# Kernel optimization log

Hardware: AMD Instinct MI355X
Metric: run time of the kernel (lower is better)

## Reference

```python
"""Hybrid decoder trunk: 4 layers, each with parallel head groups (Hymba-style).

Per layer l (residual stream h: (B, S, D)):
  u = RMSNorm(h)
  z = u @ W_in[l]                     one combined projection, columns partitioned:
    HGRN2 group : q, f, i, g          (4 x 1024)
    GLA group   : q, k (2 x 512), v, r (2 x 1024), low-rank gate code (16)
  HGRN2 (8 heads, key=value dim 128): f = lb_l + (1-lb_l) sigmoid(zf),
      S_t = diag(f_t) S_{t-1} + (1-f_t) i_t^T, o_t = S_t^T q_t, per-head RMSNorm, * silu(g)
  GLA (4 heads, dk 128, dv 256): causal short conv + silu on q,k,v,
      alpha_t = sigmoid(code_t W_a + b)^(1/16), S_t = diag(alpha_t) S_{t-1} + k_t v_t^T,
      o_t = S_t^T q_t, per-head RMSNorm, * silu(r)
  h += concat(hgrn2, gla) @ W_out[l]
  h += relu(RMSNorm(h) @ W_up)^2 @ W_down
  h += sigmoid(RMSNorm(h) @ W_pg) * (p[l] @ W_pp)
Output RMSNorm(h).
Inputs: x (B,S,D), p (DEPTH,B,S,256), stacked per-layer weights, shared lower-bound logits.
Output: (B, S, D).
"""
import jax, jax.numpy as jnp
from jax import lax

D_MODEL = 2048
BATCH = 1
SEQ = 16384
DEPTH = 4

PLE_DIM = 256
D_FF = 4 * D_MODEL
MIX_WIDTH = D_MODEL
HG_WIDTH = MIX_WIDTH // 2
HG_HEAD_DIM = 128
HG_HEADS = HG_WIDTH // HG_HEAD_DIM
GLA_WIDTH = MIX_WIDTH - HG_WIDTH
GLA_HEADS = 4
GLA_DV = GLA_WIDTH // GLA_HEADS
GLA_DK = GLA_DV // 2
GLA_KEY_WIDTH = GLA_HEADS * GLA_DK
GLA_GATE_RANK = 16
GLA_GATE_NORM = 16.0
CONV_WIDTH = 4
CHUNK = 64
EPS = 1e-6

SPLIT_POINTS = (
    HG_WIDTH,
    2 * HG_WIDTH,
    3 * HG_WIDTH,
    4 * HG_WIDTH,
    4 * HG_WIDTH + GLA_KEY_WIDTH,
    4 * HG_WIDTH + 2 * GLA_KEY_WIDTH,
    4 * HG_WIDTH + 2 * GLA_KEY_WIDTH + GLA_WIDTH,
    4 * HG_WIDTH + 2 * GLA_KEY_WIDTH + 2 * GLA_WIDTH,
)
IN_WIDTH = 4 * HG_WIDTH + 2 * GLA_KEY_WIDTH + 2 * GLA_WIDTH + GLA_GATE_RANK
CONV_CH = 2 * GLA_KEY_WIDTH + GLA_WIDTH


def rmsnorm(x, g):
    xf = x.astype(jnp.float32)
    y = xf * lax.rsqrt(jnp.mean(xf * xf, axis=-1, keepdims=True) + EPS)
    return (y * g.astype(jnp.float32)).astype(x.dtype)


def head_rmsnorm(o, g):
    B, S, H, dv = o.shape
    y = o * lax.rsqrt(jnp.mean(o * o, axis=-1, keepdims=True) + EPS)
    return (y * g.astype(jnp.float32).reshape(H, dv)).reshape(B, S, H * dv)


def causal_short_conv(x, w):
    S = x.shape[1]
    xp = jnp.pad(x, ((0, 0), (CONV_WIDTH - 1, 0), (0, 0)))
    return sum(xp[:, j:j + S] * w[j] for j in range(CONV_WIDTH))


def chunked_gated_recurrence(q, k, v, log_a):
    """S_t = diag(a_t) S_{t-1} + k_t v_t^T ; o_t = S_t^T q_t, in chunkwise form.
    q, k, log_a: (B,S,H,dk); v: (B,S,H,dv). Returns (B,S,H,dv) float32."""
    B, S, H, dk = q.shape
    dv = v.shape[-1]
    n = S // CHUNK

    def to_chunks(t):
        return t.astype(jnp.float32).reshape(B, n, CHUNK, H, t.shape[-1]).transpose(1, 0, 3, 2, 4)

    qc, kc, vc, ac = to_chunks(q), to_chunks(k), to_chunks(v), to_chunks(log_a)
    causal = jnp.tril(jnp.ones((CHUNK, CHUNK), dtype=bool))[:, :, None]

    def step(state, inp):
        qi, ki, vi, ai = inp
        b = jnp.cumsum(ai, axis=2)
        diff = b[:, :, :, None, :] - b[:, :, None, :, :]
        decay = jnp.exp(jnp.where(causal, diff, -jnp.inf))
        scores = jnp.einsum('bhtc,bhsc,bhtsc->bhts', qi, ki, decay)
        o_intra = jnp.einsum('bhts,bhsv->bhtv', scores, vi)
        o_inter = jnp.einsum('bhtc,bhcv->bhtv', qi * jnp.exp(b), state)
        b_last = b[:, :, -1:, :]
        k_dec = ki * jnp.exp(b_last - b)
        new_state = jnp.exp(b_last[:, :, 0, :])[..., None] * state + jnp.einsum('bhsc,bhsv->bhcv', k_dec, vi)
        return new_state, o_intra + o_inter

    state0 = jnp.zeros((B, H, dk, dv), jnp.float32)
    _, o = lax.scan(step, state0, (qc, kc, vc, ac))
    return o.transpose(1, 0, 3, 2, 4).reshape(B, S, H, dv)


def setup_inputs(seed: int = 0) -> dict:
    key = jax.random.key(seed)
    ks = jax.random.split(key, 24)
    f32 = jnp.float32

    def nrm(k, shape, scale):
        return jax.random.normal(k, shape, f32) * scale

    def gain(k, shape):
        return 1.0 + 0.02 * jax.random.normal(k, shape, f32)

    return {
        "x": nrm(ks[0], (BATCH, SEQ, D_MODEL), 1.0),
        "p": nrm(ks[1], (DEPTH, BATCH, SEQ, PLE_DIM), 1.0),
        "g_mix": gain(ks[2], (DEPTH, D_MODEL)),
        "w_in": nrm(ks[3], (DEPTH, D_MODEL, IN_WIDTH), D_MODEL ** -0.5),
        "lb_logits": nrm(ks[4], (DEPTH, HG_WIDTH), 1.0),
        "g_hg_norm": gain(ks[5], (DEPTH, HG_WIDTH)),
        "conv_w": nrm(ks[6], (DEPTH, CONV_WIDTH, CONV_CH), CONV_WIDTH ** -0.5),
        "w_gla_gate": nrm(ks[7], (DEPTH, GLA_GATE_RANK, GLA_KEY_WIDTH), GLA_GATE_RANK ** -0.5),
        "b_gla_gate": nrm(ks[8], (DEPTH, GLA_KEY_WIDTH), 0.1),
        "g_gla_norm": gain(ks[9], (DEPTH, GLA_WIDTH)),
        "w_out": nrm(ks[10], (DEPTH, MIX_WIDTH, D_MODEL), MIX_WIDTH ** -0.5),
        "g_mlp": gain(ks[11], (DEPTH, D_MODEL)),
        "w_up": nrm(ks[12], (DEPTH, D_MODEL, D_FF), D_MODEL ** -0.5),
        "w_down": nrm(ks[13], (DEPTH, D_FF, D_MODEL), D_FF ** -0.5),
        "g_ple": gain(ks[14], (DEPTH, D_MODEL)),
        "w_pg": nrm(ks[15], (DEPTH, D_MODEL, D_MODEL), D_MODEL ** -0.5),
        "w_pp": nrm(ks[16], (DEPTH, PLE_DIM, D_MODEL), PLE_DIM ** -0.5),
        "g_final": gain(ks[17], (D_MODEL,)),
    }


def reference(x, p, g_mix, w_in, lb_logits, g_hg_norm, conv_w, w_gla_gate, b_gla_gate,
              g_gla_norm, w_out, g_mlp, w_up, w_down, g_ple, w_pg, w_pp, g_final):
    f32 = jnp.float32
    B, S, _ = x.shape
    lb_cum = jnp.cumsum(jax.nn.softmax(lb_logits.astype(f32), axis=0), axis=0)
    h = x
    for l in range(DEPTH):
        u = rmsnorm(h, g_mix[l])
        z = u @ w_in[l]
        hq, hf, hi, hg, gq, gk, gv, gr, ga = jnp.split(z, SPLIT_POINTS, axis=-1)

        lb = lb_cum[l] - lb_cum[0]
        log_f = jnp.logaddexp(jnp.log(lb), jnp.log1p(-lb) + jax.nn.log_sigmoid(hf.astype(f32)))
        k_h = -jnp.expm1(log_f)
        hs = (B, S, HG_HEADS, HG_HEAD_DIM)
        o_h = chunked_gated_recurrence(hq.reshape(hs), k_h.reshape(hs), hi.reshape(hs), log_f.reshape(hs))
        y_h = head_rmsnorm(o_h, g_hg_norm[l]) * jax.nn.silu(hg.astype(f32))

        qkv = jax.nn.silu(causal_short_conv(jnp.concatenate([gq, gk, gv], axis=-1), conv_w[l]))
        cq, ck, cv = jnp.split(qkv, (GLA_KEY_WIDTH, 2 * GLA_KEY_WIDTH), axis=-1)
        log_alpha = jax.nn.log_sigmoid((ga @ w_gla_gate[l] + b_gla_gate[l]).astype(f32)) / GLA_GATE_NORM
        ks_ = (B, S, GLA_HEADS, GLA_DK)
        o_g = chunked_gated_recurrence((cq * GLA_DK ** -0.5).reshape(ks_), ck.reshape(ks_),
                                       cv.reshape(B, S, GLA_HEADS, GLA_DV), log_alpha.reshape(ks_))
        y_g = head_rmsnorm(o_g, g_gla_norm[l]) * jax.nn.silu(gr.astype(f32))

        y = jnp.concatenate([y_h, y_g], axis=-1).astype(h.dtype)
        h = h + y @ w_out[l]

        m = rmsnorm(h, g_mlp[l]) @ w_up[l]
        h = h + jnp.square(jax.nn.relu(m)) @ w_down[l]

        gate = jax.nn.sigmoid(rmsnorm(h, g_ple[l]) @ w_pg[l])
        h = h + gate * (p[l] @ w_pp[l])
    return rmsnorm(h, g_final)
```

## Files before the change

kernel.hip:

```cpp
#include <hip/hip_runtime.h>
#include <cstdio>
#include <cstdint>

#ifndef PROBE_GEMM
#define PROBE_GEMM 0
#endif
#ifndef PROBE_MIX
#define PROBE_MIX 0
#endif
#ifndef PROBE_BAR
#define PROBE_BAR 0
#endif
#ifndef PROBE_SCAN
#define PROBE_SCAN 0
#endif
#ifndef PROBE_GEMMR
#define PROBE_GEMMR 0
#endif
#ifndef PROBE_PRO
#define PROBE_PRO 0
#endif
#ifndef PROBE_G5
#define PROBE_G5 0
#endif
// ... 293 lines not shown
constexpr size_t WS_HBA = 20 * MiB, WS_HBB = 84 * MiB;
constexpr size_t WS_W = 148 * MiB, W_LAYER = 110 * MiB;
constexpr size_t WO_IN = 0, WO_OUT = 28 * MiB, WO_UP = 36 * MiB, WO_DN = 68 * MiB, WO_PG = 100 * MiB, WO_PP = 108 * MiB, WO_GA = 109 * MiB;
constexpr size_t WS_UNION = 588 * MiB;
constexpr size_t UO_Z = 0, UO_OBUF = 224 * MiB, UO_S = 224 * MiB, UO_SSUP = 352 * MiB, UO_A = 0, UO_PP = 256 * MiB, UO_H8 = 320 * MiB  ;
constexpr size_t WS_END = 972 * MiB;

constexpr int CW_BAR = 4096;

constexpr int RING_OFF = 0, RING_BYTES = 131072;
constexpr int LDS_BYTES = 163840;
constexpr int RTAB_OFF = RING_BYTES;
constexpr int LDSCTL_BYTES = 1024, LDSCTL_OFF = LDS_BYTES - LDSCTL_BYTES, MISC_OFF = LDSCTL_OFF + 320;

#define GAS __attribute__((address_space(1)))
#define LAS __attribute__((address_space(3)))
typedef unsigned short bf16;
typedef unsigned v4u __attribute__((ext_vector_type(4)));
typedef unsigned v2u __attribute__((ext_vector_type(2)));
typedef float f32x4 __attribute__((ext_vector_type(4)));
typedef GAS unsigned gu32;
#define LDS_WAIT() asm volatile("s_waitcnt lgkmcnt(0)" ::: "memory")
#define VM_WAIT() asm volatile("s_waitcnt vmcnt(0)" ::: "memory")
__device__ __forceinline__ unsigned f2bf(float f) { unsigned u = __builtin_bit_cast(unsigned, f); return (u + 0x7fffu + ((u >> 16) & 1u)) >> 16; }
__device__ __forceinline__ unsigned pk2(float lo, float hi) { return f2bf(lo) | (f2bf(hi) << 16); }
__device__ __forceinline__ float bf2f(bf16 b) { return __uint_as_float(((unsigned)b) << 16); }

#define XB_TMO      128
#define XB_XCNT(j)  (256  + 64 * (j))
#define XB_XSUB(j)  (1280 + 64 * (j))
#define XB_XGEN(j)  (2304 + 64 * (j))
#define XB_TOP      3328
#define XB_TOPGEN   3392
#define XCD_BAR_WORDS 3456
#define XB_SPIN_CAP (1u << 20)
__device__ __forceinline__ unsigned xb_ld(unsigned* p)              { return __hip_atomic_load(p, __ATOMIC_RELAXED, __HIP_MEMORY_SCOPE_AGENT); }
__device__ __forceinline__ unsigned xb_add(unsigned* p, unsigned v) { return __hip_atomic_fetch_add(p, v, __ATOMIC_RELAXED, __HIP_MEMORY_SCOPE_AGENT); }
__device__ __forceinline__ unsigned xb_xcc_id() { return (unsigned)__builtin_amdgcn_s_getreg((3 << 11) | 20) & 0xFu; }
#define XB_SPIN(cond, bar) do { unsigned _sp = 0; while (cond) { __builtin_amdgcn_s_sleep(1); \
    if ((++_sp & 255u) == 0u) { if (xb_ld(&(bar)[XB_TMO])) break; if (_sp > XB_SPIN_CAP) { atomicAdd(&(bar)[XB_TMO], 1u); break; } } } } while (0)
struct XcdBarrier { unsigned* bar; unsigned x; volatile LAS unsigned* st; };
__device__ __forceinline__ XcdBarrier xcd_barrier_post(unsigned* bar, volatile LAS unsigned* st) {
    XcdBarrier b; b.bar = bar; b.x = xb_xcc_id(); b.st = st;
    if (threadIdx.x == 0) (void)xb_add(&bar[XB_XCNT(b.x)], 1u);
    return b;
}
__device__ __forceinline__ void xcd_barrier_complete(unsigned* bar, unsigned x, unsigned& nloc, unsigned& nx) {
    const unsigned G = gridDim.x * gridDim.y * gridDim.z;
    unsigned sum, cnt, mine, sp = 0u;
    for (;;) {
        sum = 0u; cnt = 0u; mine = 0u;
#pragma unroll 1
        for (unsigned j = 0; j < 16; ++j) { const unsigned c = xb_ld(&bar[XB_XCNT(j)]); sum += c; cnt += (c > 0u) ? 1u : 0u; mine = (j == x) ? c : mine; }
        if (sum == G) break;
        __builtin_amdgcn_s_sleep(1);
        if ((++sp & 255u) == 0u) { if (xb_ld(&bar[XB_TMO])) break; if (sp > XB_SPIN_CAP) { atomicAdd(&bar[XB_TMO], 1u); break; } }
    }
    nloc = mine > 0u ? mine : 1u; nx = cnt > 0u ? cnt : 1u;
}
__device__ __forceinline__ void xcd_barrier(const XcdBarrier& b, unsigned* barw_in) {
    asm volatile("s_waitcnt vmcnt(0)" ::: "memory");
    __syncthreads();
    if (threadIdx.x == 0) {
        unsigned* bar = barw_in; asm volatile("" : "+s"(bar));
        __builtin_amdgcn_s_waitcnt(0);
        unsigned nloc = b.st[0], nx = b.st[1];
        if (nloc == 0u) { xcd_barrier_complete(bar, b.x, nloc, nx); b.st[0] = nloc; b.st[1] = nx; }
        const unsigned old = xb_add(&bar[XB_XSUB(b.x)], 1u);
        const unsigned gen = old / nloc;
        if (old + 1u == (gen + 1u) * nloc) {
            __builtin_amdgcn_fence(__ATOMIC_RELEASE, "agent");
            asm volatile("s_waitcnt vmcnt(0)" ::: "memory");
            const unsigned og = xb_add(&bar[XB_TOP], 1u);
            const unsigned tg = og / nx;
            if (og + 1u == (tg + 1u) * nx) xb_add(&bar[XB_TOPGEN], 1u);
            else XB_SPIN(xb_ld(&bar[XB_TOPGEN]) == tg, bar);
            __builtin_amdgcn_fence(__ATOMIC_ACQUIRE, "agent");
            xb_add(&bar[XB_XGEN(b.x)], 1u);
            asm volatile("s_waitcnt vmcnt(0)" ::: "memory");
        } else {
            XB_SPIN(xb_ld(&bar[XB_XGEN(b.x)]) == gen, bar);
            __builtin_amdgcn_fence(__ATOMIC_ACQUIRE, "agent");
            asm volatile("s_waitcnt vmcnt(0)" ::: "memory");
        }
    }
    __syncthreads();
}

struct Args {
    const float *x, *p, *g_mix, *w_in, *lb_logits, *g_hg, *conv_w, *w_gate, *b_gate, *g_gla, *w_out, *g_mlp, *w_up, *w_down, *g_ple, *w_pg, *w_pp, *g_final;
    float* out; unsigned char* ws; int ph_lo, ph_hi;
};
struct Frame {
    LAS unsigned char* lds;
    int tid, lane, wave, G, gw, NGW;
};
__device__ __forceinline__ float wave_sum(float v) {
    v += pg8::dpp_get<0xB1>(v); v += pg8::dpp_get<0x4E>(v); v += pg8::dpp_get<0x141>(v); v += pg8::dpp_get<0x140>(v);
    return pg8::sum_xor32(pg8::sum_xor16(v));
}
__device__ __forceinline__ float sigmoidf_(float x) { return __builtin_amdgcn_rcpf(1.0f + __builtin_amdgcn_exp2f(x * -1.4426950408889634f)); }
__device__ __forceinline__ float siluf_(float x) { return x * __builtin_amdgcn_rcpf(1.0f + __builtin_amdgcn_exp2f(x * -1.4426950408889634f)); }

template <bool F8 = false, bool TILED = true>
__device__ __forceinline__ void transpose_item(const float* W, int ldw, int k0, int n0, int ncols, bf16* WT, int K, int nrow0, const float* g, LAS float* scr, int lane) {
    const int r4 = lane >> 4, c4 = lane & 15;
    f32x4 v[16];
#pragma unroll
    for (int i = 0; i < 16; ++i) { const int row = 4 * i + r4; v[i] = (f32x4){0.f, 0.f, 0.f, 0.f}; if (c4 * 4 < ncols) v[i] = *(const f32x4*)(W + (size_t)(k0 + row) * ldw + n0 + c4 * 4); }
#pragma unroll
    for (int i = 0; i < 16; ++i) { const int row = 4 * i + r4; const float gs = (g ? g[k0 + row] : 1.0f) * (F8 ? pg8::F8_WSCALE : 1.0f);
        *(LAS f32x4*)(scr + row * 68 + ((c4 * 4) ^ ((row >> 3) << 2))) = v[i] * gs; }
    LDS_WAIT(); asm volatile("" ::: "memory");
    if constexpr (TILED) {
        const int r = lane >> 2, kp = lane & 3;
#pragma unroll
        for (int j = 0; j < 8; ++j) { const int blk = j >> 2, gq = (j >> 1) & 1, ksub = j & 1, k8 = ksub * 4 + kp, n = blk * 32 + pg8::perm32(16 * gq + r), q = nrow0 + blk * 32 + 16 * gq + r;
            const LAS float* s = scr + (8 * k8) * 68 + (n ^ (k8 << 2));
            if constexpr (F8) {
                v2u o8; o8.x = pg8::cvt_pk_fp8x4(s[0 * 68], s[1 * 68], s[2 * 68], s[3 * 68]); o8.y = pg8::cvt_pk_fp8x4(s[4 * 68], s[5 * 68], s[6 * 68], s[7 * 68]);
                *(GAS v2u*)((unsigned char*)WT + (((size_t)(q >> 4) * (K >> 6) + (k0 >> 6)) << 10) + (q & 15) * 64 + 8 * k8) = o8;
            } else {
                v4u o; o.x = pg8::cvt_pk_bf16(s[0 * 68], s[1 * 68]); o.y = pg8::cvt_pk_bf16(s[2 * 68], s[3 * 68]); o.z = pg8::cvt_pk_bf16(s[4 * 68], s[5 * 68]); o.w = pg8::cvt_pk_bf16(s[6 * 68], s[7 * 68]);
                *(GAS v4u*)(WT + (((size_t)(q >> 4) * (K >> 5) + (k0 >> 5) + ksub) << 9) + (q & 15) * 32 + 8 * kp) = o; } }
    } else {
    const int c = lane & 7;
    #pragma unroll
        for (int j = 0; j < 8; ++j) { const int n = (lane >> 3) + 8 * j; const LAS float* s = scr + (8 * c) * 68 + (n ^ (c << 2));
            if constexpr (F8) {
                v2u o8; o8.x = pg8::cvt_pk_fp8x4(s[0 * 68], s[1 * 68], s[2 * 68], s[3 * 68]); o8.y = pg8::cvt_pk_fp8x4(s[4 * 68], s[5 * 68], s[6 * 68], s[7 * 68]);
                if (n < ncols) *(GAS v2u*)((unsigned char*)WT + (size_t)(nrow0 + n) * K + k0 + 8 * c) = o8; continue; }
            v4u o; o.x = pg8::cvt_pk_bf16(s[0 * 68], s[1 * 68]); o.y = pg8::cvt_pk_bf16(s[2 * 68], s[3 * 68]); o.z = pg8::cvt_pk_bf16(s[4 * 68], s[5 * 68]); o.w = pg8::cvt_pk_bf16(s[6 * 68], s[7 * 68]);
            if (n < ncols) *(GAS v4u*)(WT + (size_t)(nrow0 + n) * K + k0 + 8 * c) = o; }
}
    LDS_WAIT(); asm volatile("" ::: "memory");
}

__device__ __forceinline__ void prologue(const Args& a, Frame& F) {
    LAS float* scr = (LAS float*)(F.lds + RING_OFF + F.wave * 17408);
    constexpr int I_IN = 32 * 112, I_GA = 32, I_OUT = 32 * 32, I_UP = 32 * 128, I_DN = 128 * 32, I_PG = 32 * 32, I_PP = 4 * 32;
    constexpr int I_LAYER = I_IN + I_GA + I_OUT + I_UP + I_DN + I_PG + I_PP;
    for (int it = F.gw; it < DEPTH * I_LAYER; it += F.NGW) {
        const int l = it / I_LAYER; int r = it % I_LAYER;
        unsigned char* wl = a.ws + WS_W + (size_t)l * W_LAYER;
        if (r < I_IN) { const int kb = r / 112, nb = r % 112; transpose_item(a.w_in + (size_t)l * D * INW, INW, 64 * kb, 64 * nb, 64, (bf16*)(wl + WO_IN), D, 64 * nb, a.g_mix + l * D, scr, F.lane); continue; } r -= I_IN;
        if (r < I_GA) { transpose_item<false, false>(a.w_in + (size_t)l * D * INW, INW, 64 * r, ZW, 16, (bf16*)(wl + WO_GA), D, 0, a.g_mix + l * D, scr, F.lane); continue; } r -= I_GA;
        if (r < I_OUT) { const int kb = r / 32, nb = r % 32; transpose_item(a.w_out + (size_t)l * D * D, D, 64 * kb, 64 * nb, 64, (bf16*)(wl + WO_OUT), D, 64 * nb, nullptr, scr, F.lane); continue; } r -= I_OUT;
        if (r < I_UP) { const int kb = r / 128, nb = r % 128; transpose_item(a.w_up + (size_t)l * D * FF, FF, 64 * kb, 64 * nb, 64, (bf16*)(wl + WO_UP), D, 64 * nb, a.g_mlp + l * D, scr, F.lane); continue; } r -= I_UP;
        if (r < I_DN) { const int kb = r / 32, nb = r % 32; transpose_item(a.w_down + (size_t)l * FF * D, D, 64 * kb, 64 * nb, 64, (bf16*)(wl + WO_DN), FF, 64 * nb, nullptr, scr, F.lane); continue; } r -= I_DN;
        if (r < I_PG) { const int kb = r / 32, nb = r % 32; transpose_item<true>(a.w_pg + (size_t)l * D * D, D, 64 * kb, 64 * nb, 64, (bf16*)(wl + WO_PG), D, 64 * nb, a.g_ple + l * D, scr, F.lane); continue; } r -= I_PG;
        { const int kb = r / 32, nb = r % 32; transpose_item(a.w_pp + (size_t)l * PLE * D, D, 64 * kb, 64 * nb, 64, (bf16*)(wl + WO_PP), PLE, 64 * nb, nullptr, scr, F.lane); }
    }
    bf16* hb = (bf16*)(a.ws + WS_HBA); float* st = (float*)(a.ws + WS_STATS);
    LAS unsigned char* xb = F.lds + RING_OFF;
    __syncthreads();
    for (int g = blockIdx.x; g < M / 16; g += F.G) {
        f32x4 v[2][8];
#pragma unroll
        for (int r = 0; r < 2; ++r) { const GAS f32x4* xr = (const GAS f32x4*)(a.x + (size_t)(g * 16 + 2 * F.wave + r) * D) + F.lane;
#pragma unroll
            for (int j = 0; j < 8; ++j) v[r][j] = xr[64 * j]; }
#pragma unroll
        for (int r = 0; r < 2; ++r) { const int lr = 2 * F.wave + r, m = g * 16 + lr; float s = 0.f;
#pragma unroll
            for (int j = 0; j < 8; ++j) { const f32x4 q = v[r][j]; s += (q.x * q.x + q.y * q.y) + (q.z * q.z + q.w * q.w); v2u w; w.x = pg8::cvt_pk_bf16(q.x, q.y); w.y = pg8::cvt_pk_bf16(q.z, q.w);
                *(LAS v2u*)(xb + lr * 4160 + (F.lane + 64 * j) * 8) = w; }
            s = wave_sum(s);
            if (F.lane < 32) st[(size_t)m * 32 + F.lane] = (F.lane == 0) ? s : 0.f; }
        __syncthreads();
#pragma unroll
        for (int k = 0; k < 8; ++k) { const int sub = F.wave * 8 + k;
            const v4u w = *(const LAS v4u*)(xb + (F.lane >> 2) * 4160 + (sub * 32 + (F.lane & 3) * 8) * 2);
            *(GAS v4u*)(hb + (((size_t)g * (D >> 5) + sub) << 9) + F.lane * 8) = w; }
        __syncthreads();
    }
}

__device__ __forceinline__ void ga_phase(const Args& a, Frame& F, const bf16* hb, const bf16* wga, const float* stats, float* GA) {
    typedef short bf16x8g __attribute__((ext_vector_type(8)));
    const int fr = F.lane & 15, fq = F.lane >> 4, tl = F.wave & 3, kh = F.wave >> 2;
    LAS f32x4* part = (LAS f32x4*)(F.lds);
    for (int t = blockIdx.x * 4 + tl; t < M / 16; t += F.G * 4) {
        const int row0 = t * 16;
        const bf16* ap = hb + pg8::tile_rc(row0 + fr, kh * (D / 2) + fq * 8, D);
        const bf16* bp = wga + (size_t)fr * D + kh * (D / 2) + fq * 8;
        f32x4 acc = {0.f, 0.f, 0.f, 0.f};
#pragma unroll 8
        for (int kk = 0; kk < D / 64; ++kk) {
            const bf16x8g av = *(const bf16x8g*)(ap + kk * 512), bv = *(const bf16x8g*)(bp + kk * 32);
            acc = __builtin_amdgcn_mfma_f32_16x16x32_bf16(av, bv, acc, 0, 0, 0); }
        if (kh == 1) part[tl * 64 + F.lane] = acc;
        __syncthreads();
        if (kh == 0) {
            acc = acc + part[tl * 64 + F.lane];
            const f32x4* sp = (const f32x4*)(stats + (size_t)(row0 + fr) * 32 + fq * 8); const f32x4 s0 = sp[0], s1 = sp[1];
            float sv = ((s0[0] + s0[1]) + (s0[2] + s0[3])) + ((s1[0] + s1[1]) + (s1[2] + s1[3]));
            sv = pg8::sum_xor16(sv); sv = pg8::sum_xor32(sv);
            const float rstd = __builtin_amdgcn_rsqf(sv * (1.0f / D) + EPS);
#pragma unroll
            for (int i = 0; i < 4; ++i) GA[(size_t)(row0 + 4 * fq + i) * GRANK + fr] = acc[i] * __builtin_bit_cast(float, __builtin_amdgcn_ds_bpermute((4 * fq + i) * 4, __builtin_bit_cast(int, rstd)));
        }
        __syncthreads();
    }
}

__device__ __forceinline__ void pb_phase(const Args& a, Frame& F, int l) {
    const GAS f32x4* src = (const GAS f32x4*)(a.p + (size_t)l * M * PLE); GAS v2u* dst = (GAS v2u*)(a.ws + WS_PB);
    const size_t n4 = (size_t)M * PLE / 4;
    const size_t stride = (size_t)F.G * 512;
    for (size_t i0 = (size_t)blockIdx.x * 512 + F.tid; i0 < n4; i0 += 8 * stride) {
        f32x4 v[8];
#pragma unroll
        for (int j = 0; j < 8; ++j) { const size_t i = i0 + j * stride; v[j] = (i < n4) ? src[i] : (f32x4){0.f, 0.f, 0.f, 0.f}; }
#pragma unroll
        for (int j = 0; j < 8; ++j) { const size_t i = i0 + j * stride; if (i < n4) { v2u w; w.x = pg8::cvt_pk_bf16(v[j].x, v[j].y); w.y = pg8::cvt_pk_bf16(v[j].z, v[j].w); dst[i] = w; } }
    }
}

namespace mx {
typedef short bf16x8 __attribute__((ext_vector_type(8)));
typedef float f32x2v __attribute__((ext_vector_type(2)));
constexpr int AR = 0;
constexpr int RS128 = 272, RS256 = 528, TS = 144;
constexpr int RW128 = 256, RW256 = 512;
constexpr int A_RAWQ = 0, A_RAWK = 17408, A_RAWV = 34816;
constexpr int A_GAT = 69632;
constexpr int A_QT = 73728, A_KT = 91136, A_KDT = A_QT, A_VT = 108544, A_P = 145408;
constexpr int A_TOT = 154624, A_RED = 156672, A_DV = 158720, A_EMV = 159232, A_END = 159744;
constexpr int A_YST = A_QT;
static_assert(AR + A_END <= LDSCTL_OFF, "mixer arena vs LDS control words");
constexpr int E_TOTAL = 8 * 128 * 128 + 4 * 256 * 128;
constexpr int SUPER = 4, NSUPER = NCHUNK / SUPER;
constexpr float XCL = 100.0f;

template <int DV> __device__ __forceinline__ size_t st_off(int v, int k4, int fq) { return ((size_t)((2 * k4 + (fq >> 1)) * DV + v) << 4) + 8 * (fq & 1); }
__device__ __forceinline__ float clampx(float x) { return fminf(fmaxf(x, -XCL), XCL); }
__device__ __forceinline__ void wg_sync() { asm volatile("s_waitcnt vmcnt(0) lgkmcnt(0)" ::: "memory"); __builtin_amdgcn_s_barrier(); asm volatile("" ::: "memory"); }
__device__ __forceinline__ void wg_sync_lds() { asm volatile("s_waitcnt lgkmcnt(0)" ::: "memory"); __builtin_amdgcn_s_barrier(); asm volatile("" ::: "memory"); }
__device__ __forceinline__ unsigned pk(float lo, float hi) { return pg8::cvt_pk_bf16(lo, hi); }

template <bool GLA, bool M3>
__device__ __forceinline__ void raw_issue(LAS unsigned char* ar, const int wave, const int lane, const bf16* Z, const float* GAg, const unsigned char* zero_page, const int t0, const int hu, const int buf) {
    const int oK = (!GLA && !M3 && buf) ? A_RAWQ : A_RAWK, oV = A_RAWV + ((!GLA && !M3 && buf) ? 17408 : 0);
#define MX_DMA(src, dstoff) __builtin_amdgcn_global_load_lds((const unsigned*)(src), (LAS unsigned*)(ar + (dstoff)), 16, 0, 0)
    if (!GLA) {
#pragma unroll
        for (int i = 0; i < 2; ++i) { const int pi = wave + 8 * i, row = 4 * pi + (lane >> 4), pc = lane & 15;
            const bf16* src = Z + pg8::tile_rc(t0 + row, hu * 128 + pc * 8, ZW);
            if (M3) MX_DMA(src + ZC_HQ * 16, A_RAWQ + pi * 1024);
            MX_DMA(src + ZC_HF * 16, oK + pi * 1024);
            MX_DMA(src + ZC_HI * 16, oV + pi * 1024); }
    } else {
#pragma unroll
        for (int i = 0; i < 3; ++i) { const int pi = wave + 8 * i;
            if (pi < 17) { int row = 4 * pi + (lane >> 4); row = row < 67 ? row : 66; const int pc = lane & 15, t = t0 - 3 + row;
                const unsigned char* base = (t < 0) ? (zero_page + pc * 16) : (const unsigned char*)(Z + pg8::tile_rc(t < 0 ? 0 : t, hu * 128 + pc * 8, ZW));
                const unsigned char* sq = (t < 0) ? base : base + ZC_GQ * 32; const unsigned char* sk = (t < 0) ? base : base + ZC_GK * 32;
                if (M3) MX_DMA(sq, A_RAWQ + pi * 1024);
                MX_DMA(sk, A_RAWK + pi * 1024); } }
#pragma unroll
        for (int i = 0; i < 5; ++i) { const int pi = wave + 8 * i;
            if (pi < 34) { int row = 2 * pi + (lane >> 5); row = row < 67 ? row : 66; const int pc = lane & 31, t = t0 - 3 + row;
                const unsigned char* sv = (t < 0) ? (zero_page + pc * 16) : (const unsigned char*)(Z + pg8::tile_rc(t < 0 ? 0 : t, ZC_GV + hu * 256 + pc * 8, ZW));
                MX_DMA(sv, A_RAWV + pi * 1024); } }
        if (wave < 4) MX_DMA(GAg + (size_t)t0 * GRANK + wave * 256 + lane * 4, A_GAT + wave * 1024);
    }
#undef MX_DMA
}

template <bool GLA, bool M3> struct Carry {
    static constexpr int DV = GLA ? 256 : 128, NVT = DV / 128;
    f32x4 acc[M3 ? 1 : DV / 16];
    v4u S[M3 ? NVT : 1][4];
    float dsum, lb;
};

template <bool GLA, bool M3>
__device__ __forceinline__ void mix_step(const Args& a, LAS unsigned char* ar, const int wave, const int lane, const int l, const int chunk, const int hu, const int j4,
                                         const bool has_next, const int nchunk, const int nhu,
                                         const bf16* Z, const float* GAg, const unsigned char* zero_page, bf16* SB, bf16* SSUP, float* DSUP, bf16* Y, Carry<GLA, M3>& C) {
    const int tid = wave * 64 + lane, t0 = chunk * CHUNK;
    constexpr int DV = GLA ? 256 : 128, NVT = DV / 128;
    const int c = tid & 127, seg = tid >> 7;
    const int fr = lane & 15, fq = lane >> 4;
    const int chq = GLA ? (1024 + hu * 128) : (hu * 128);
    const size_t eoff = GLA ? (131072 + hu * 32768) : (hu * 16384);
    const size_t sbase = (size_t)chunk * E_TOTAL + eoff, supbase = (size_t)(chunk / SUPER) * E_TOTAL + eoff;
    float ck0 = 0.f, ck1 = 0.f, ck2 = 0.f, ck3 = 0.f, cq0 = 0.f, cq1 = 0.f, cq2 = 0.f, cq3 = 0.f, bgv = 0.f, wg[GRANK];
    if (GLA) {
        const float* cwk = a.conv_w + (size_t)l * 4 * CONVC + 512 + hu * 128 + c; ck0 = cwk[0]; ck1 = cwk[CONVC]; ck2 = cwk[2 * CONVC]; ck3 = cwk[3 * CONVC];
        if (M3) { const float* cwq = a.conv_w + (size_t)l * 4 * CONVC + hu * 128 + c; cq0 = cwq[0]; cq1 = cwq[CONVC]; cq2 = cwq[2 * CONVC]; cq3 = cwq[3 * CONVC]; }
        const float* wgp = a.w_gate + (size_t)l * GRANK * GKW + hu * 128 + c; bgv = a.b_gate[(size_t)l * GKW + hu * 128 + c];
#pragma unroll
        for (int r = 0; r < GRANK; ++r) wg[r] = wgp[r * GKW];
    }
    wg_sync();
    constexpr bool DBUF = !GLA && !M3;
    const int oK = (DBUF && (j4 & 1)) ? A_RAWQ : A_RAWK, oV = A_RAWV + ((DBUF && (j4 & 1)) ? 17408 : 0);
    if (DBUF && has_next) raw_issue<GLA, M3>(ar, wave, lane, Z, GAg, zero_page, nchunk * CHUNK, nhu, (j4 + 1) & 1);
    constexpr bool HOIST = M3 && !GLA;
    v4u dsl[M3 ? NVT : 1][4]; v2u gate[M3 ? NVT : 1][4];
    const bf16* dsrc = (j4 < SUPER - 1) ? (SB + sbase) : (const bf16*)zero_page;
    const int gcol0 = GLA ? (ZC_GR + hu * 256) : (ZC_HG + hu * 128);
    if (HOIST) {
#pragma unroll
        for (int jv = 0; jv < NVT; ++jv) {
#pragma unroll
            for (int k4 = 0; k4 < 4; ++k4) dsl[jv][k4] = *(const v4u*)(dsrc + st_off<DV>((wave + 8 * jv) * 16 + fr, k4, fq));
#pragma unroll
            for (int tt = 0; tt < 4; ++tt) gate[jv][tt] = *(const v2u*)(Z + pg8::tile_rc(t0 + tt * 16 + fr, gcol0 + (wave + 8 * jv) * 16 + 4 * fq, ZW)); }
    }
    {
        const int sg = tid >> 7;
#pragma unroll
        for (int j = 0; j < NVT; ++j) { const int v = (tid & 127) + 128 * j; unsigned w[8];
            if (!GLA) {
#pragma unroll
                for (int i = 0; i < 8; ++i) { const unsigned lo = *(const LAS bf16*)(ar + oV + (sg * 16 + 2 * i) * RW128 + v * 2), hi = *(const LAS bf16*)(ar + oV + (sg * 16 + 2 * i + 1) * RW128 + v * 2); w[i] = lo | (hi << 16); }
            } else {
                const float* cw = a.conv_w + (size_t)l * 4 * CONVC + 1024 + hu * 256 + v; const float w0 = cw[0], w1 = cw[CONVC], w2 = cw[2 * CONVC], w3 = cw[3 * CONVC];
                float x0 = bf2f(*(const LAS bf16*)(ar + A_RAWV + (sg * 16 + 0) * RW256 + v * 2)), x1 = bf2f(*(const LAS bf16*)(ar + A_RAWV + (sg * 16 + 1) * RW256 + v * 2)), x2 = bf2f(*(const LAS bf16*)(ar + A_RAWV + (sg * 16 + 2) * RW256 + v * 2));
                float o[16];
#pragma unroll
                for (int i = 0; i < 16; ++i) { const float x3 = bf2f(*(const LAS bf16*)(ar + A_RAWV + (sg * 16 + i + 3) * RW256 + v * 2)); o[i] = siluf_(w0 * x0 + w1 * x1 + w2 * x2 + w3 * x3); x0 = x1; x1 = x2; x2 = x3; }
#pragma unroll
                for (int i = 0; i < 8; ++i) w[i] = pk(o[2 * i], o[2 * i + 1]);
            }
            v4u wa = {w[0], w[1], w[2], w[3]}, wb = {w[4], w[5], w[6], w[7]};
            *(LAS v4u*)(ar + A_VT + v * TS + sg * 32) = wa; *(LAS v4u*)(ar + A_VT + v * TS + sg * 32 + 16) = wb; }
    }
    {
        float lf[16], kk[16], qq[16];
        if (!GLA) {
            const float lb = C.lb;
#pragma unroll
            for (int i = 0; i < 16; ++i) { const int lt = seg * 16 + i; const float zf = bf2f(*(const LAS bf16*)(ar + oK + lt * RW128 + c * 2));
                const float en = __builtin_amdgcn_exp2f(zf * -1.4426950408889634f), sg = __builtin_amdgcn_rcpf(1.0f + en), f = lb + (1.0f - lb) * sg;
                lf[i] = __builtin_amdgcn_logf(f); kk[i] = (1.0f - lb) * (en * sg);
                if (M3) qq[i] = bf2f(*(const LAS bf16*)(ar + A_RAWQ + lt * RW128 + c * 2)); }
        } else {
            float xk0 = bf2f(*(const LAS bf16*)(ar + A_RAWK + (seg * 16 + 0) * RW128 + c * 2)), xk1 = bf2f(*(const LAS bf16*)(ar + A_RAWK + (seg * 16 + 1) * RW128 + c * 2)), xk2 = bf2f(*(const LAS bf16*)(ar + A_RAWK + (seg * 16 + 2) * RW128 + c * 2));
            float xq0 = 0.f, xq1 = 0.f, xq2 = 0.f;
            if (M3) { xq0 = bf2f(*(const LAS bf16*)(ar + A_RAWQ + (seg * 16 + 0) * RW128 + c * 2)); xq1 = bf2f(*(const LAS bf16*)(ar + A_RAWQ + (seg * 16 + 1) * RW128 + c * 2)); xq2 = bf2f(*(const LAS bf16*)(ar + A_RAWQ + (seg * 16 + 2) * RW128 + c * 2)); }
#pragma unroll
            for (int i = 0; i < 16; ++i) { const int lt = seg * 16 + i;
                const float xk3 = bf2f(*(const LAS bf16*)(ar + A_RAWK + (lt + 3) * RW128 + c * 2)); kk[i] = siluf_(ck0 * xk0 + ck1 * xk1 + ck2 * xk2 + ck3 * xk3); xk0 = xk1; xk1 = xk2; xk2 = xk3;
                if (M3) { const float xq3 = bf2f(*(const LAS bf16*)(ar + A_RAWQ + (lt + 3) * RW128 + c * 2)); qq[i] = siluf_(cq0 * xq0 + cq1 * xq1 + cq2 * xq2 + cq3 * xq3) * 0.08838834764831845f; xq0 = xq1; xq1 = xq2; xq2 = xq3; }
                float xg = bgv; const LAS f32x4* gr = (const LAS f32x4*)(ar + A_GAT + lt * 64);
#pragma unroll
                for (int r4 = 0; r4 < 4; ++r4) { const f32x4 gv = gr[r4]; xg += gv[0] * wg[4 * r4] + gv[1] * wg[4 * r4 + 1] + gv[2] * wg[4 * r4 + 2] + gv[3] * wg[4 * r4 + 3]; }
                lf[i] = (fminf(xg, 0.f) * 1.4426950408889634f - __builtin_amdgcn_logf(1.0f + __builtin_amdgcn_exp2f(fabsf(xg) * -1.4426950408889634f))) * (1.0f / 16.0f); }
        }
#pragma unroll
        for (int i = 1; i < 16; ++i) lf[i] += lf[i - 1];
        ((LAS float*)(ar + A_TOT))[seg * 128 + c] = lf[15];
        wg_sync_lds();
        if (!DBUF && has_next) raw_issue<GLA, M3>(ar, wave, lane, Z, GAg, zero_page, nchunk * CHUNK, nhu, 0);
        const float t0s = ((const LAS float*)(ar + A_TOT))[c], t1s = ((const LAS float*)(ar + A_TOT))[128 + c], t2s = ((const LAS float*)(ar + A_TOT))[256 + c], t3s = ((const LAS float*)(ar + A_TOT))[384 + c];
        const float mref = t0s + t1s, blast = (t0s + t1s) + (t2s + t3s);
        const float off = (seg == 0) ? 0.f : (seg == 1) ? t0s : (seg == 2) ? (t0s + t1s) : ((t0s + t1s) + t2s);
        if (seg == 0) { ((LAS float*)(ar + A_DV))[c] = __builtin_amdgcn_exp2f(blast); if (M3) ((LAS float*)(ar + A_EMV))[c] = __builtin_amdgcn_exp2f(mref); }
        if (M3) {
#pragma unroll
            for (int i = 0; i < 16; ++i) { const int lt = seg * 16 + i; const float b = off + lf[i];
                const unsigned qk = pk(qq[i] * __builtin_amdgcn_exp2f(fminf(b - mref, XCL)), kk[i] * __builtin_amdgcn_exp2f(fminf(mref - b, XCL)));
                *(LAS bf16*)(ar + A_QT + lt * RS128 + c * 2) = (bf16)(qk & 0xffffu);
                *(LAS bf16*)(ar + A_KT + lt * RS128 + c * 2) = (bf16)(qk >> 16); }
        } else {
            unsigned w[8];
#pragma unroll
            for (int i = 0; i < 8; ++i) { const float b0 = off + lf[2 * i], b1 = off + lf[2 * i + 1]; w[i] = pk(kk[2 * i] * __builtin_amdgcn_exp2f(blast - b0), kk[2 * i + 1] * __builtin_amdgcn_exp2f(blast - b1)); }
            v4u wa = {w[0], w[1], w[2], w[3]}, wb = {w[4], w[5], w[6], w[7]};
            *(LAS v4u*)(ar + A_KDT + c * TS + seg * 32) = wa; *(LAS v4u*)(ar + A_KDT + c * TS + seg * 32 + 16) = wb;
            if (seg == 0) { C.dsum += blast; if (j4 == SUPER - 1) DSUP[(size_t)(chunk / SUPER) * 1536 + chq + c] = __builtin_amdgcn_exp2f(C.dsum); }
        }
    }
    wg_sync_lds();
    if (!M3) {
        const bf16x8 a0 = *(const LAS bf16x8*)(ar + A_KDT + (wave * 16 + fr) * TS + fq * 16), a1 = *(const LAS bf16x8*)(ar + A_KDT + (wave * 16 + fr) * TS + fq * 16 + 64);
        const f32x4 dv = *(const LAS f32x4*)(ar + A_DV + (wave * 16 + 4 * fq) * 4);
        const size_t orow = ((size_t)(wave * DV + (fq & 1) * 16 + fr) << 4) + 4 * (fq & ~1);
#pragma unroll
        for (int vt = 0; vt < DV / 16; vt += 2) {
            f32x4 t2[2];
#pragma unroll
            for (int h = 0; h < 2; ++h) {
                const bf16x8 b0 = *(const LAS bf16x8*)(ar + A_VT + ((vt + h) * 16 + fr) * TS + fq * 16), b1 = *(const LAS bf16x8*)(ar + A_VT + ((vt + h) * 16 + fr) * TS + fq * 16 + 64);
                f32x4 t = {0.f, 0.f, 0.f, 0.f};
                t = __builtin_amdgcn_mfma_f32_16x16x32_bf16(a0, b0, t, 0, 0, 0);
                t = __builtin_amdgcn_mfma_f32_16x16x32_bf16(a1, b1, t, 0, 0, 0);
                t2[h] = t; }
            if (j4 < SUPER - 1) {
                const auto r0 = __builtin_amdgcn_permlane16_swap(pk(t2[0][0], t2[0][1]), pk(t2[1][0], t2[1][1]), false, false);
                const auto r1 = __builtin_amdgcn_permlane16_swap(pk(t2[0][2], t2[0][3]), pk(t2[1][2], t2[1][3]), false, false);
                v4u o; o.x = (unsigned)r0[0]; o.y = (unsigned)r1[0]; o.z = (unsigned)r0[1]; o.w = (unsigned)r1[1];
                *(v4u*)(SB + sbase + (size_t)vt * 16 * 16 + orow) = o; }
            C.acc[vt] = C.acc[vt] * dv + t2[0]; C.acc[vt + 1] = C.acc[vt + 1] * dv + t2[1];
            if (j4 == SUPER - 1) {
                const auto r0 = __builtin_amdgcn_permlane16_swap(pk(C.acc[vt][0], C.acc[vt][1]), pk(C.acc[vt + 1][0], C.acc[vt + 1][1]), false, false);
                const auto r1 = __builtin_amdgcn_permlane16_swap(pk(C.acc[vt][2], C.acc[vt][3]), pk(C.acc[vt + 1][2], C.acc[vt + 1][3]), false, false);
                v4u o; o.x = (unsigned)r0[0]; o.y = (unsigned)r1[0]; o.z = (unsigned)r0[1]; o.w = (unsigned)r1[1];
                *(v4u*)(SSUP + supbase + (size_t)vt * 16 * 16 + orow) = o; } }
    } else {
        {
            const int tt = wave & 3;
#pragma unroll
            for (int j = 0; j < 2; ++j) { const int st = (wave >> 2) * 2 + j;
                f32x4 acc = {0.f, 0.f, 0.f, 0.f};
#pragma unroll
                for (int k4 = 0; k4 < 4; ++k4) { const bf16x8 ak = *(const LAS bf16x8*)(ar + A_KT + (st * 16 + fr) * RS128 + fq * 16 + k4 * 64), bq = *(const LAS bf16x8*)(ar + A_QT + (tt * 16 + fr) * RS128 + fq * 16 + k4 * 64);
                    acc = __builtin_amdgcn_mfma_f32_16x16x32_bf16(ak, bq, acc, 0, 0, 0); }
#pragma unroll
                for (int i = 0; i < 4; ++i) acc[i] = (st * 16 + 4 * fq + i <= tt * 16 + fr) ? acc[i] : 0.f;
                v2u o; o.x = pk(acc[0], acc[1]); o.y = pk(acc[2], acc[3]);
                *(LAS v2u*)(ar + A_P + (tt * 16 + fr) * TS + (st * 16 + 4 * fq) * 2) = o; }
        }
        if (!HOIST) {
#pragma unroll
            for (int jv = 0; jv < NVT; ++jv)
#pragma unroll
                for (int tt = 0; tt < 4; ++tt) gate[jv][tt] = *(const v2u*)(Z + pg8::tile_rc(t0 + tt * 16 + fr, gcol0 + (wave + 8 * jv) * 16 + 4 * fq, ZW));
        }
        wg_sync_lds();
        f32x4 oacc[NVT][4];
#pragma unroll
        for (int jv = 0; jv < NVT; ++jv) { const int vt = wave + 8 * jv;
            const bf16x8 va0 = *(const LAS bf16x8*)(ar + A_VT + (vt * 16 + fr) * TS + fq * 16), va1 = *(const LAS bf16x8*)(ar + A_VT + (vt * 16 + fr) * TS + fq * 16 + 64);
            bf16x8 sa[4];
            if (!HOIST) {
#pragma unroll
                for (int k4 = 0; k4 < 4; ++k4) dsl[jv][k4] = *(const v4u*)(dsrc + st_off<DV>(vt * 16 + fr, k4, fq));
            }
#pragma unroll
            for (int k4 = 0; k4 < 4; ++k4) { const f32x4 e0 = *(const LAS f32x4*)(ar + A_EMV + (k4 * 32 + fq * 8) * 4), e1 = *(const LAS f32x4*)(ar + A_EMV + (k4 * 32 + fq * 8 + 4) * 4);
                const v4u sp = C.S[jv][k4]; v4u w;
                w.x = pk(pg8::bf_lo(sp.x) * e0[0], pg8::bf_hi(sp.x) * e0[1]); w.y = pk(pg8::bf_lo(sp.y) * e0[2], pg8::bf_hi(sp.y) * e0[3]);
                w.z = pk(pg8::bf_lo(sp.z) * e1[0], pg8::bf_hi(sp.z) * e1[1]); w.w = pk(pg8::bf_lo(sp.w) * e1[2], pg8::bf_hi(sp.w) * e1[3]);
                sa[k4] = __builtin_bit_cast(bf16x8, w); }
#pragma unroll
            for (int tt = 0; tt < 4; ++tt) { f32x4 acc = {0.f, 0.f, 0.f, 0.f};
                const bf16x8 p0 = *(const LAS bf16x8*)(ar + A_P + (tt * 16 + fr) * TS + fq * 16);
                acc = __builtin_amdgcn_mfma_f32_16x16x32_bf16(va0, p0, acc, 0, 0, 0);
                if (tt >= 2) { const bf16x8 p1 = *(const LAS bf16x8*)(ar + A_P + (tt * 16 + fr) * TS + fq * 16 + 64); acc = __builtin_amdgcn_mfma_f32_16x16x32_bf16(va1, p1, acc, 0, 0, 0); }
#pragma unroll
                for (int k4 = 0; k4 < 4; ++k4) { const bf16x8 bq = *(const LAS bf16x8*)(ar + A_QT + (tt * 16 + fr) * RS128 + fq * 16 + k4 * 64); acc = __builtin_amdgcn_mfma_f32_16x16x32_bf16(sa[k4], bq, acc, 0, 0, 0); }
                oacc[jv][tt] = acc; }
            {
#pragma unroll
                for (int k4 = 0; k4 < 4; ++k4) { const f32x4 d0 = *(const LAS f32x4*)(ar + A_DV + (k4 * 32 + fq * 8) * 4), d1 = *(const LAS f32x4*)(ar + A_DV + (k4 * 32 + fq * 8 + 4) * 4);
                    const v4u sp = C.S[jv][k4], dl = dsl[jv][k4]; v4u w;
                    w.x = pk(pg8::bf_lo(sp.x) * d0[0] + pg8::bf_lo(dl.x), pg8::bf_hi(sp.x) * d0[1] + pg8::bf_hi(dl.x)); w.y = pk(pg8::bf_lo(sp.y) * d0[2] + pg8::bf_lo(dl.y), pg8::bf_hi(sp.y) * d0[3] + pg8::bf_hi(dl.y));
                    w.z = pk(pg8::bf_lo(sp.z) * d1[0] + pg8::bf_lo(dl.z), pg8::bf_hi(sp.z) * d1[1] + pg8::bf_hi(dl.z)); w.w = pk(pg8::bf_lo(sp.w) * d1[2] + pg8::bf_lo(dl.w), pg8::bf_hi(sp.w) * d1[3] + pg8::bf_hi(dl.w));
                    C.S[jv][k4] = w; }
            }
        }
#pragma unroll
        for (int tt = 0; tt < 4; ++tt) { float ss = 0.f;
#pragma unroll
            for (int jv = 0; jv < NVT; ++jv) ss += (oacc[jv][tt][0] * oacc[jv][tt][0] + oacc[jv][tt][1] * oacc[jv][tt][1]) + (oacc[jv][tt][2] * oacc[jv][tt][2] + oacc[jv][tt][3] * oacc[jv][tt][3]);
            ss = pg8::sum_xor16(ss); ss = pg8::sum_xor32(ss);
            if (fq == 0) ((LAS float*)(ar + A_RED))[(tt * 16 + fr) * 8 + wave] = ss; }
        wg_sync_lds();
        const float* gn = GLA ? (a.g_gla + (size_t)l * GLAW + hu * 256) : (a.g_hg + (size_t)l * HGW + hu * 128);
#pragma unroll
        for (int tt = 0; tt < 4; ++tt) { const int t = tt * 16 + fr;
            const f32x4 r0 = *(const LAS f32x4*)(ar + A_RED + t * 32), r1 = *(const LAS f32x4*)(ar + A_RED + t * 32 + 16);
            const float ms = (((r0[0] + r0[1]) + (r0[2] + r0[3])) + ((r1[0] + r1[1]) + (r1[2] + r1[3]))) * (1.0f / DV);
            const float rstd = __builtin_amdgcn_rsqf(ms + EPS);
#pragma unroll
            for (int jv = 0; jv < NVT; ++jv) { const int v = (wave + 8 * jv) * 16 + 4 * fq;
                const f32x4 g4 = *(const f32x4*)(gn + v); const v2u gw = gate[jv][tt];
                const float y0 = oacc[jv][tt][0] * rstd * g4[0] * siluf_(pg8::bf_lo(gw.x)), y1 = oacc[jv][tt][1] * rstd * g4[1] * siluf_(pg8::bf_hi(gw.x));
                const float y2 = oacc[jv][tt][2] * rstd * g4[2] * siluf_(pg8::bf_lo(gw.y)), y3 = oacc[jv][tt][3] * rstd * g4[3] * siluf_(pg8::bf_hi(gw.y));
                v2u o; o.x = pk(y0, y1); o.y = pk(y2, y3);
                *(LAS v2u*)(ar + A_YST + t * (GLA ? RS256 : RS128) + v * 2) = o; } }
        wg_sync_lds();
        {
            constexpr int PPR = DV / 8;
            const int ycol0 = GLA ? (1024 + hu * 256) : (hu * 128);
#pragma unroll
            for (int i = 0; i < (64 * PPR) / 512; ++i) { const int sidx = wave + 8 * i, rg = sidx / (DV / 32), scol = sidx % (DV / 32), r = rg * 16 + (lane >> 2), cc = scol * 32 + (lane & 3) * 8;
                *(v4u*)(Y + pg8::tile_rc(t0 + r, ycol0 + cc, 2048)) = *(const LAS v4u*)(ar + A_YST + r * (GLA ? RS256 : RS128) + cc * 2); }
        }
    }
}

template <bool GLA, bool M3>
__device__ __forceinline__ void mix_head(const Args& a, LAS unsigned char* ar, const int wave, const int l, const int sc, const int hu, const bf16* Z, const float* GAg, const unsigned char* zero_page, bf16* SB, bf16* SSUP, float* DSUP, bf16* Y) {
    constexpr int DV = GLA ? 256 : 128, NVT = DV / 128;
    Carry<GLA, M3> C; C.dsum = 0.f; C.lb = 0.f;
    {
        const int lane = pg8::fresh_lane(), tid = wave * 64 + lane, fr = lane & 15, fq = lane >> 4;
        raw_issue<GLA, M3>(ar, wave, lane, Z, GAg, zero_page, sc * SUPER * CHUNK, hu, 0);
        if (!GLA) { const int ch = hu * 128 + (tid & 127); float lg[DEPTH], mxv = -1e30f;
#pragma unroll
            for (int j = 0; j < DEPTH; ++j) { lg[j] = a.lb_logits[j * HGW + ch]; mxv = fmaxf(mxv, lg[j]); }
            float den = 0.f, num = 0.f;
#pragma unroll
            for (int j = 0; j < DEPTH; ++j) { const float e = __expf(lg[j] - mxv); den += e; if (j >= 1 && j <= l) num += e; }
            C.lb = num / den; }
        if (M3) {
            const size_t supbase = (size_t)sc * E_TOTAL + (GLA ? (131072 + hu * 32768) : (hu * 16384));
#pragma unroll
// ... 262 lines not shown
```

Measured before the change: 7.420 ms.

## Compute GLA gate projection with MFMA and write prologue hidden state directly

The GLA low-rank gate logits (16-rank dot per channel per timestep) move from per-thread scalar FMA loops over 16 registers to one bf16 MFMA per 16-row tile. The results are staged in the A_QT LDS region and read back in the scan loop. This frees 8 registers and cuts VALU work, but rounds the gate code and weights to bf16 and adds an LDS round-trip plus a barrier. Separately, the prologue's x-to-bf16 conversion now writes the tiled layout straight to global memory per wave, dropping the LDS staging and two block barriers at the cost of less coalesced stores.

```diff
diff --git a/kernel.hip b/kernel.hip
--- a/kernel.hip
+++ b/kernel.hip
@@ -469,27 +469,18 @@
         { const int kb = r / 32, nb = r % 32; transpose_item(a.w_pp + (size_t)l * PLE * D, D, 64 * kb, 64 * nb, 64, (bf16*)(wl + WO_PP), PLE, 64 * nb, nullptr, scr, F.lane); }
     }
     bf16* hb = (bf16*)(a.ws + WS_HBA); float* st = (float*)(a.ws + WS_STATS);
-    LAS unsigned char* xb = F.lds + RING_OFF;
-    __syncthreads();
-    for (int g = blockIdx.x; g < M / 16; g += F.G) {
+    for (int m0 = F.gw; m0 < M; m0 += 2 * F.NGW) {
         f32x4 v[2][8];
 #pragma unroll
-        for (int r = 0; r < 2; ++r) { const GAS f32x4* xr = (const GAS f32x4*)(a.x + (size_t)(g * 16 + 2 * F.wave + r) * D) + F.lane;
-#pragma unroll
-            for (int j = 0; j < 8; ++j) v[r][j] = xr[64 * j]; }
-#pragma unroll
-        for (int r = 0; r < 2; ++r) { const int lr = 2 * F.wave + r, m = g * 16 + lr; float s = 0.f;
-#pragma unroll
-            for (int j = 0; j < 8; ++j) { const f32x4 q = v[r][j]; s += (q.x * q.x + q.y * q.y) + (q.z * q.z + q.w * q.w); v2u w; w.x = pg8::cvt_pk_bf16(q.x, q.y); w.y = pg8::cvt_pk_bf16(q.z, q.w);
-                *(LAS v2u*)(xb + lr * 4160 + (F.lane + 64 * j) * 8) = w; }
+        for (int r = 0; r < 2; ++r) { const int m = m0 + r * F.NGW; if (m < M) { const GAS f32x4* xr = (const GAS f32x4*)(a.x + (size_t)m * D) + F.lane;
+#pragma unroll
+            for (int j = 0; j < 8; ++j) v[r][j] = xr[64 * j]; } }
+#pragma unroll
+        for (int r = 0; r < 2; ++r) { const int m = m0 + r * F.NGW; if (m < M) { float s = 0.f;
+#pragma unroll
+            for (int j = 0; j < 8; ++j) { const f32x4 q = v[r][j]; s += (q.x * q.x + q.y * q.y) + (q.z * q.z + q.w * q.w); v2u w; w.x = pg8::cvt_pk_bf16(q.x, q.y); w.y = pg8::cvt_pk_bf16(q.z, q.w); *(GAS v2u*)(hb + pg8::tile_rc(m, 4 * (F.lane + 64 * j), D)) = w; }
             s = wave_sum(s);
-            if (F.lane < 32) st[(size_t)m * 32 + F.lane] = (F.lane == 0) ? s : 0.f; }
-        __syncthreads();
-#pragma unroll
-        for (int k = 0; k < 8; ++k) { const int sub = F.wave * 8 + k;
-            const v4u w = *(const LAS v4u*)(xb + (F.lane >> 2) * 4160 + (sub * 32 + (F.lane & 3) * 8) * 2);
-            *(GAS v4u*)(hb + (((size_t)g * (D >> 5) + sub) << 9) + F.lane * 8) = w; }
-        __syncthreads();
+            if (F.lane < 32) st[(size_t)m * 32 + F.lane] = (F.lane == 0) ? s : 0.f; } }
     }
 }
 
@@ -603,18 +594,34 @@
     const int chq = GLA ? (1024 + hu * 128) : (hu * 128);
     const size_t eoff = GLA ? (131072 + hu * 32768) : (hu * 16384);
     const size_t sbase = (size_t)chunk * E_TOTAL + eoff, supbase = (size_t)(chunk / SUPER) * E_TOTAL + eoff;
-    float ck0 = 0.f, ck1 = 0.f, ck2 = 0.f, ck3 = 0.f, cq0 = 0.f, cq1 = 0.f, cq2 = 0.f, cq3 = 0.f, bgv = 0.f, wg[GRANK];
+    float ck0 = 0.f, ck1 = 0.f, ck2 = 0.f, ck3 = 0.f, cq0 = 0.f, cq1 = 0.f, cq2 = 0.f, cq3 = 0.f, bgv = 0.f;
+    float wgf[8];
     if (GLA) {
         const float* cwk = a.conv_w + (size_t)l * 4 * CONVC + 512 + hu * 128 + c; ck0 = cwk[0]; ck1 = cwk[CONVC]; ck2 = cwk[2 * CONVC]; ck3 = cwk[3 * CONVC];
         if (M3) { const float* cwq = a.conv_w + (size_t)l * 4 * CONVC + hu * 128 + c; cq0 = cwq[0]; cq1 = cwq[CONVC]; cq2 = cwq[2 * CONVC]; cq3 = cwq[3 * CONVC]; }
-        const float* wgp = a.w_gate + (size_t)l * GRANK * GKW + hu * 128 + c; bgv = a.b_gate[(size_t)l * GKW + hu * 128 + c];
-#pragma unroll
-        for (int r = 0; r < GRANK; ++r) wg[r] = wgp[r * GKW];
+        bgv = a.b_gate[(size_t)l * GKW + hu * 128 + c];
+        const float* wgp = a.w_gate + (size_t)l * GRANK * GKW + (size_t)((fq & 1) * 8) * GKW + hu * 128 + wave * 16 + fr;
+#pragma unroll
+        for (int r = 0; r < 8; ++r) wgf[r] = (fq < 2) ? wgp[r * GKW] : 0.f;
     }
     wg_sync();
     constexpr bool DBUF = !GLA && !M3;
     const int oK = (DBUF && (j4 & 1)) ? A_RAWQ : A_RAWK, oV = A_RAWV + ((DBUF && (j4 & 1)) ? 17408 : 0);
     if (DBUF && has_next) raw_issue<GLA, M3>(ar, wave, lane, Z, GAg, zero_page, nchunk * CHUNK, nhu, (j4 + 1) & 1);
+    constexpr int XGP = 132;
+    if (GLA) {
+        const bf16x8 bw = __builtin_bit_cast(bf16x8, (v4u){pk(wgf[0], wgf[1]), pk(wgf[2], wgf[3]), pk(wgf[4], wgf[5]), pk(wgf[6], wgf[7])});
+#pragma unroll
+        for (int tt = 0; tt < 4; ++tt) {
+            const LAS f32x4* gp = (const LAS f32x4*)(ar + A_GAT + (tt * 16 + fr) * 64 + (fq & 1) * 32); const f32x4 g0 = gp[0], g1 = gp[1];
+            const v4u aw = {pk(g0[0], g0[1]), pk(g0[2], g0[3]), pk(g1[0], g1[1]), pk(g1[2], g1[3])};
+            const bf16x8 ag = __builtin_bit_cast(bf16x8, (fq < 2) ? aw : (v4u){0u, 0u, 0u, 0u});
+            f32x4 xa = {0.f, 0.f, 0.f, 0.f};
+            xa = __builtin_amdgcn_mfma_f32_16x16x32_bf16(ag, bw, xa, 0, 0, 0);
+#pragma unroll
+            for (int i = 0; i < 4; ++i) ((LAS float*)(ar + A_QT))[(tt * 16 + 4 * fq + i) * XGP + wave * 16 + fr] = xa[i]; }
+        wg_sync_lds();
+    }
     constexpr bool HOIST = M3 && !GLA;
     v4u dsl[M3 ? NVT : 1][4]; v2u gate[M3 ? NVT : 1][4];
     const bf16* dsrc = (j4 < SUPER - 1) ? (SB + sbase) : (const bf16*)zero_page;
@@ -663,9 +670,7 @@
             for (int i = 0; i < 16; ++i) { const int lt = seg * 16 + i;
                 const float xk3 = bf2f(*(const LAS bf16*)(ar + A_RAWK + (lt + 3) * RW128 + c * 2)); kk[i] = siluf_(ck0 * xk0 + ck1 * xk1 + ck2 * xk2 + ck3 * xk3); xk0 = xk1; xk1 = xk2; xk2 = xk3;
                 if (M3) { const float xq3 = bf2f(*(const LAS bf16*)(ar + A_RAWQ + (lt + 3) * RW128 + c * 2)); qq[i] = siluf_(cq0 * xq0 + cq1 * xq1 + cq2 * xq2 + cq3 * xq3) * 0.08838834764831845f; xq0 = xq1; xq1 = xq2; xq2 = xq3; }
-                float xg = bgv; const LAS f32x4* gr = (const LAS f32x4*)(ar + A_GAT + lt * 64);
-#pragma unroll
-                for (int r4 = 0; r4 < 4; ++r4) { const f32x4 gv = gr[r4]; xg += gv[0] * wg[4 * r4] + gv[1] * wg[4 * r4 + 1] + gv[2] * wg[4 * r4 + 2] + gv[3] * wg[4 * r4 + 3]; }
+                const float xg = bgv + ((const LAS float*)(ar + A_QT))[lt * XGP + c];
                 lf[i] = (fminf(xg, 0.f) * 1.4426950408889634f - __builtin_amdgcn_logf(1.0f + __builtin_amdgcn_exp2f(fabsf(xg) * -1.4426950408889634f))) * (1.0f / 16.0f); }
         }
 #pragma unroll
```

New measurement: 7.381 ms, median of 2. About the same (-0.5%).
